# Optimization experiments

Measured on AMD Instinct MI355X. Metric: run time of the kernel, lower is better.

## Reference

```python
import math
import jax, jax.numpy as jnp
from jax import lax

D_MODEL = 2048
BATCH = 4
SEQ = 2048
DEPTH = 1
DEC_BATCH = 16
DEC_SEQ = 16

CHUNK = 64
N_META = 16
PROMPT_PAD = (-N_META) % CHUNK
RW_HEAD = 64
RW_DIM = D_MODEL // 2
RW_HEADS = RW_DIM // RW_HEAD
RW_DECAY_LORA = 96
RW_AAA_LORA = 96
RW_GATE_LORA = 256
RW_SHIFT_COLS = 3 * RW_DIM + RW_DECAY_LORA + RW_AAA_LORA + RW_GATE_LORA
RW_SPLITS = (RW_DIM, 2 * RW_DIM, 3 * RW_DIM, 3 * RW_DIM + RW_DECAY_LORA, 3 * RW_DIM + RW_DECAY_LORA + RW_AAA_LORA)
RW_GN_EPS = 64e-5
SSM_HEAD = 64
SSM_DIM = D_MODEL
SSM_HEADS = SSM_DIM // SSM_HEAD
SSM_GROUPS = 4
SSM_HPG = SSM_HEADS // SSM_GROUPS
SSM_STATE = 128
CONV_W = 4
CONV_DIM = SSM_DIM + 2 * SSM_GROUPS * SSM_STATE
RMS_EPS = 1e-5
N_IN = RW_SHIFT_COLS + SSM_DIM + CONV_DIM + SSM_HEADS + 2 * D_MODEL
IN_SPLITS = (RW_SHIFT_COLS, RW_SHIFT_COLS + SSM_DIM, RW_SHIFT_COLS + SSM_DIM + CONV_DIM, RW_SHIFT_COLS + SSM_DIM + CONV_DIM + SSM_HEADS)
D_FF = 5632
LN_EPS = 1e-5
ALPHA = (2 * DEPTH) ** 0.25
BETA = (8 * DEPTH) ** -0.25


def layer_norm(x, g, b):
    xf = x.astype(jnp.float32)
    mu = jnp.mean(xf, axis=-1, keepdims=True)
    var = jnp.mean(jnp.square(xf - mu), axis=-1, keepdims=True)
    return ((xf - mu) * lax.rsqrt(var + LN_EPS) * g + b).astype(x.dtype)


def swiglu(x, w_gu, w_dn):
    g, u = jnp.split(x @ w_gu, 2, axis=-1)
    return (jax.nn.silu(g) * u) @ w_dn


def token_shift(p, hist, mu):
    prev = jnp.concatenate([hist.astype(p.dtype), p[:, :-1]], axis=1)
    return p + (prev - p) * mu, p[:, -1:]


def causal_dwconv(u, hist, w, b):
    l = u.shape[1]
    full = jnp.concatenate([hist.astype(u.dtype), u], axis=1)
    out = b + sum(full[:, i:i + l] * w[i] for i in range(CONV_W))
    return out, full[:, l:]


def rwkv7_mix(p_rw, shift_hist, wkv0, rw_mu, rw_w0, rw_w2, rw_a0, rw_a2, rw_g2, rw_kk, rw_ka, rw_rk, rw_gn_w, rw_gn_b):
    f32 = jnp.float32
    ps, new_shift = token_shift(p_rw, shift_hist, rw_mu)
    r, k, v, wd, ad, gd = jnp.split(ps, RW_SPLITS, axis=-1)
    b, l = r.shape[:2]
    w_log = -jax.nn.softplus(-(rw_w0 + jnp.tanh(wd) @ rw_w2).astype(f32)) - 0.5
    decay = jnp.exp(-jnp.exp(w_log))
    a = jax.nn.sigmoid((rw_a0 + ad @ rw_a2).astype(f32))
    g = jax.nn.sigmoid(gd) @ rw_g2
    hd = lambda t: t.reshape(b, l, RW_HEADS, RW_HEAD).astype(f32)
    r, k, v, decay, a = hd(r), hd(k), hd(v), hd(decay), hd(a)
    kk = k * rw_kk
    kk = kk / jnp.maximum(jnp.linalg.norm(kk, axis=-1, keepdims=True), 1e-12)
    k = k * (1.0 + (a - 1.0) * rw_ka)

    def step(S, inp):
        r_t, w_t, k_t, v_t, kk_t, a_t = inp
        sa = jnp.einsum('bhvk,bhk->bhv', S, -kk_t)
        S = S * w_t[:, :, None, :] + sa[..., None] * (kk_t * a_t)[:, :, None, :] + v_t[..., None] * k_t[:, :, None, :]
        return S, jnp.einsum('bhvk,bhk->bhv', S, r_t)

    tm = lambda t: jnp.moveaxis(t, 1, 0)
    wkv_t, y = lax.scan(step, wkv0.astype(f32), (tm(r), tm(decay), tm(k), tm(v), tm(kk), tm(a)))
    y = jnp.moveaxis(y, 0, 1)
    mu = jnp.mean(y, axis=-1, keepdims=True)
    var = jnp.mean(jnp.square(y - mu), axis=-1, keepdims=True)
    yn = ((y - mu) * lax.rsqrt(var + RW_GN_EPS)).reshape(b, l, RW_DIM) * rw_gn_w + rw_gn_b
    bonus = (jnp.sum(r * k * rw_rk, axis=-1, keepdims=True) * v).reshape(b, l, RW_DIM)
    out = ((yn + bonus) * g).astype(p_rw.dtype)
    return out, new_shift, wkv_t.astype(wkv0.dtype)


def ssd_scan(x, dt, a, bm, cm, h0, chunk):
    b, l = x.shape[:2]
    nc = l // chunk
    x = x.reshape(b, nc, chunk, SSM_GROUPS, SSM_HPG, SSM_HEAD)
    dt = dt.reshape(b, nc, chunk, SSM_GROUPS, SSM_HPG)
    bm = bm.reshape(b, nc, chunk, SSM_GROUPS, SSM_STATE)
    cm = cm.reshape(b, nc, chunk, SSM_GROUPS, SSM_STATE)
    acs = jnp.cumsum(dt * a.reshape(SSM_GROUPS, SSM_HPG), axis=2)
    xdt = x * dt[..., None]
    causal = jnp.tril(jnp.ones((chunk, chunk), dtype=bool))[:, :, None, None]
    seg = acs[:, :, :, None] - acs[:, :, None, :]
    lmat = jnp.exp(jnp.where(causal, seg, -jnp.inf))
    cb = jnp.einsum('bcign,bcjgn->bcijg', cm, bm)
    y_diag = jnp.einsum('bcijgh,bcjghp->bcighp', cb[..., None] * lmat, xdt)
    to_end = jnp.exp(acs[:, :, -1:] - acs)
    states = jnp.einsum('bcjgn,bcjghp->bcghpn', bm, xdt * to_end[..., None])
    chunk_decay = jnp.exp(acs[:, :, -1])

    def carry(h, inp):
        st, dec = inp
        return h * dec[..., None, None] + st, h

    h0g = h0.reshape(b, SSM_GROUPS, SSM_HPG, SSM_HEAD, SSM_STATE)
    h_t, h_in = lax.scan(carry, h0g, (jnp.moveaxis(states, 1, 0), jnp.moveaxis(chunk_decay, 1, 0)))
    h_in = jnp.moveaxis(h_in, 0, 1)
    y_off = jnp.einsum('bcign,bcghpn->bcighp', cm, h_in) * jnp.exp(acs)[..., None]
    y = (y_diag + y_off).reshape(b, l, SSM_HEADS, SSM_HEAD)
    return y, h_t.reshape(b, SSM_HEADS, SSM_HEAD, SSM_STATE)


def mamba2_mix(p_z, p_xbc, p_dt, conv_hist, ssm0, pad, chunk, conv_w, conv_b, dt_bias, a_log, d_skip, ssm_norm_w):
    f32 = jnp.float32
    xbc, new_conv = causal_dwconv(p_xbc, conv_hist, conv_w, conv_b)
    xbc = jax.nn.silu(xbc)
    xs, bm, cm = jnp.split(xbc, (SSM_DIM, SSM_DIM + SSM_GROUPS * SSM_STATE), axis=-1)
    b, l = xs.shape[:2]
    dt = jax.nn.softplus((p_dt + dt_bias).astype(f32))
    a = -jnp.exp(a_log.astype(f32))
    xh = xs.reshape(b, l, SSM_HEADS, SSM_HEAD).astype(f32)
    bm = bm.reshape(b, l, SSM_GROUPS, SSM_STATE).astype(f32)
    cm = cm.reshape(b, l, SSM_GROUPS, SSM_STATE).astype(f32)
    padf = lambda t: jnp.pad(t, ((0, 0), (pad, 0)) + ((0, 0),) * (t.ndim - 2))
    y, ssm_t = ssd_scan(padf(xh), padf(dt), a, padf(bm), padf(cm), ssm0.astype(f32), chunk)
    y = y[:, pad:] + xh * d_skip[:, None]
    y = y.reshape(b, l, SSM_DIM) * jax.nn.silu(p_z.astype(f32))
    yg = y.reshape(b, l, SSM_GROUPS, SSM_DIM // SSM_GROUPS)
    yg = yg * lax.rsqrt(jnp.mean(jnp.square(yg), axis=-1, keepdims=True) + RMS_EPS)
    out = (yg.reshape(b, l, SSM_DIM) * ssm_norm_w).astype(p_z.dtype)
    return out, new_conv, ssm_t.astype(ssm0.dtype)


def trunk_layer(x, shift_hist, wkv0, conv_hist, ssm0, pad, chunk, lw):
    x = layer_norm(ALPHA * x + 0.5 * swiglu(x, lw['ffn1_gu'], lw['ffn1_dn']), lw['ln1_g'], lw['ln1_b'])
    proj = x @ lw['w_in']
    p_rw, p_z, p_xbc, p_dt, p_gate = jnp.split(proj, IN_SPLITS, axis=-1)
    y_rw, new_shift, wkv_t = rwkv7_mix(p_rw, shift_hist, wkv0, lw['rw_mu'], lw['rw_w0'], lw['rw_w2'], lw['rw_a0'], lw['rw_a2'], lw['rw_g2'], lw['rw_kk'], lw['rw_ka'], lw['rw_rk'], lw['rw_gn_w'], lw['rw_gn_b'])
    y_ssm, new_conv, ssm_t = mamba2_mix(p_z, p_xbc, p_dt, conv_hist, ssm0, pad, chunk, lw['conv_w'], lw['conv_b'], lw['dt_bias'], lw['a_log'], lw['d_skip'], lw['ssm_norm_w'])
    g_a, g_b = jnp.split(jax.nn.sigmoid(p_gate + lw['b_gate']), 2, axis=-1)
    merged = g_a * (y_rw @ lw['w_rw_out']) + g_b * (y_ssm @ lw['w_ssm_out'])
    x = layer_norm(ALPHA * x + merged @ lw['w_out'], lw['ln2_g'], lw['ln2_b'])
    x = layer_norm(ALPHA * x + 0.5 * swiglu(x, lw['ffn2_gu'], lw['ffn2_dn']), lw['ln3_g'], lw['ln3_b'])
    return x, new_shift, wkv_t, new_conv, ssm_t


def setup_inputs(seed: int = 0) -> dict:
    key = jax.random.key(seed)
    ks = iter(jax.random.split(key, 64))

    def nrm(shape, scale):
        return jax.random.normal(next(ks), shape, jnp.float32) * scale

    def unif(shape, lo, hi):
        return jax.random.uniform(next(ks), shape, jnp.float32, lo, hi)

    L = DEPTH
    dt0 = jnp.exp(unif((L, SSM_HEADS), math.log(1e-3), math.log(1e-1)))
    return {
        'x_prompt': nrm((BATCH, SEQ, D_MODEL), 1.0),
        'x_sample': nrm((DEC_BATCH, DEC_SEQ, D_MODEL), 1.0),
        'state_rwkv_shift': nrm((L, DEC_BATCH, 1, RW_SHIFT_COLS), 1.0),
        'state_wkv': nrm((L, DEC_BATCH, RW_HEADS, RW_HEAD, RW_HEAD), 0.3),
        'state_conv': nrm((L, DEC_BATCH, CONV_W - 1, CONV_DIM), 1.0),
        'state_ssm': nrm((L, DEC_BATCH, SSM_HEADS, SSM_HEAD, SSM_STATE), 0.1),
        'meta_tokens': nrm((N_META, D_MODEL), 1.0),
        'ffn1_gu': nrm((L, D_MODEL, 2 * D_FF), D_MODEL ** -0.5),
        'ffn1_dn': nrm((L, D_FF, D_MODEL), BETA * D_FF ** -0.5),
        'ln1_g': 1.0 + nrm((L, D_MODEL), 0.02),
        'ln1_b': nrm((L, D_MODEL), 0.02),
        'w_in': nrm((L, D_MODEL, N_IN), D_MODEL ** -0.5),
        'b_gate': nrm((L, 2 * D_MODEL), 0.1),
        'rw_mu': unif((L, RW_SHIFT_COLS), 0.0, 1.0),
        'rw_w0': unif((L, RW_DIM), -6.0, -1.0),
        'rw_w2': nrm((L, RW_DECAY_LORA, RW_DIM), 0.1 * RW_DECAY_LORA ** -0.5),
        'rw_a0': nrm((L, RW_DIM), 0.1),
        'rw_a2': nrm((L, RW_AAA_LORA, RW_DIM), RW_AAA_LORA ** -0.5),
        'rw_g2': nrm((L, RW_GATE_LORA, RW_DIM), RW_GATE_LORA ** -0.5),
        'rw_kk': 0.85 + nrm((L, RW_HEADS, RW_HEAD), 0.02),
        'rw_ka': 1.0 + nrm((L, RW_HEADS, RW_HEAD), 0.02),
        'rw_rk': nrm((L, RW_HEADS, RW_HEAD), 0.1),
        'rw_gn_w': 1.0 + nrm((L, RW_DIM), 0.02),
        'rw_gn_b': nrm((L, RW_DIM), 0.02),
        'conv_w': nrm((L, CONV_W, CONV_DIM), CONV_W ** -0.5),
        'conv_b': nrm((L, CONV_DIM), 0.02),
        'dt_bias': dt0 + jnp.log(-jnp.expm1(-dt0)),
        'a_log': jnp.log(unif((L, SSM_HEADS), 1.0, 16.0)),
        'd_skip': 1.0 + nrm((L, SSM_HEADS), 0.1),
        'ssm_norm_w': 1.0 + nrm((L, SSM_DIM), 0.02),
        'w_rw_out': nrm((L, RW_DIM, D_MODEL), RW_DIM ** -0.5),
        'w_ssm_out': nrm((L, SSM_DIM, D_MODEL), SSM_DIM ** -0.5),
        'w_out': nrm((L, D_MODEL, D_MODEL), BETA * D_MODEL ** -0.5),
        'ln2_g': 1.0 + nrm((L, D_MODEL), 0.02),
# ... rest of the reference not shown
```

## Files before the change

### kernel.hip

```cpp
#include <hip/hip_runtime.h>
#include <hip/hip_cooperative_groups.h>
#include <cstdio>
#include <cstdint>
namespace cg = cooperative_groups;

#ifndef MK_SINGLE_LAUNCH
#define MK_SINGLE_LAUNCH 1
#endif

namespace pg8 {
#define PG8_LAS __attribute__((address_space(3)))
typedef unsigned short bf16_t;
typedef short bf16x8 __attribute__((ext_vector_type(8)));
typedef float f32x4 __attribute__((ext_vector_type(4)));
typedef unsigned u32x4 __attribute__((ext_vector_type(4)));
constexpr int BM = 256, BK = 64, HALF = 128, HTB = HALF * BK * 2  , STAGE_BYTES = 8 * HTB, NXCD = 8, WGM = 8;

__host__ __device__ __forceinline__ int lds_byte(int r, int c) { const int st = (r >> 4) * 2 + (c >> 5), rr = r & 15, cc = c & 31, ob = rr * 64 + cc * 2; return st * 1024 + (ob ^ (((ob >> 9) & 1) << 5)); }
__host__ __device__ __forceinline__ void stage_rc(int b, int& R, int& C) { const int st = b / 1024, sb = b % 1024, swz = sb ^ (((sb >> 9) & 1) << 5); R = (st >> 1) * 16 + swz / 64; C = (st & 1) * 32 + (swz % 64) / 2; }
__host__ __device__ __forceinline__ int perm32(int rho) { const int n = rho >> 4, i = rho & 15; return 8 * (i >> 2) + 4 * n + (i & 3); }

struct Unit { int pm, pn; };
struct Gemm { const bf16_t* A; const bf16_t* Bt; int M, N, K; };

// ... 341 lines not shown
        const int cc = lane & 7;
#pragma unroll
        for (int j = 0; j < 4; ++j) { const int n = (lane >> 3) + 8 * j; const LAS float* s = scr + (8 * cc) * 33 + n;
            u32x4 o; o.x = pk2(s[0 * 33], s[1 * 33]); o.y = pk2(s[2 * 33], s[3 * 33]); o.z = pk2(s[4 * 33], s[5 * 33]); o.w = pk2(s[6 * 33], s[7 * 33]);
            *(u32x4*)(WT + (size_t)(n0 + n) * K + k0 + 8 * cc) = o; }
        asm volatile("s_waitcnt lgkmcnt(0)" ::: "memory");
    }
}
__device__ __forceinline__ void build_lorat(const Params& p, const Ctx& c) {
    bf16* LT = (bf16*)(p.ws + WS_LORAT); const float* w2 = PIN(I_W2); const float* a2 = PIN(I_A2); const float* g2 = PIN(I_G2);
    const int gt = blockIdx.x * 512 + c.tid, ngt = gridDim.x * 512;
    for (int idx = gt; idx < 3072 * 512; idx += ngt) { const int k = idx / 3072, n = idx - k * 3072; float v = 0.f;
        if (n < 1024) { if (k < 96) v = w2[k * 1024 + n]; }
        else if (n < 2048) { if (k >= 96 && k < 192) v = a2[(k - 96) * 1024 + (n - 1024)]; }
        else { if (k >= 256) v = g2[(k - 256) * 1024 + (n - 2048)]; }
        LT[(size_t)n * 512 + k] = (bf16)(pk2(v, 0.f) & 0xffffu); }
}
template <bool FINAL> __device__ __forceinline__ void phase_ln(const Params& p, const Ctx& c, const float* gam, const float* bet) {
    const float* PRE = (const float*)(p.ws + WS_PRE); bf16* XB = (bf16*)(p.ws + WS_XB);
    f32x4 gv[8], bv[8];
#pragma unroll
    for (int j = 0; j < 8; ++j) { gv[j] = ((const f32x4*)gam)[c.lane + 64 * j]; bv[j] = ((const f32x4*)bet)[c.lane + 64 * j]; }
    for (int row = c.gw; row < MROWS; row += c.ngw) {
        float* yo = nullptr; if (FINAL) { yo = yrow_ptr(p, row); if (!yo) continue; }
        const f32x4* src = (const f32x4*)(PRE + (size_t)row * D); f32x4 v[8]; float s = 0.f;
#pragma unroll
        for (int j = 0; j < 8; ++j) { v[j] = src[c.lane + 64 * j]; s += (v[j][0] + v[j][1]) + (v[j][2] + v[j][3]); }
        const float mean = wave_sum(s) * (1.f / D); float q = 0.f;
#pragma unroll
        for (int j = 0; j < 8; ++j) { v[j] = v[j] - mean; q += (v[j][0] * v[j][0] + v[j][1] * v[j][1]) + (v[j][2] * v[j][2] + v[j][3] * v[j][3]); }
        const float rstd = 1.f / sqrtf(wave_sum(q) * (1.f / D) + LN_EPS);
#pragma unroll
        for (int j = 0; j < 8; ++j) { const f32x4 o = v[j] * rstd * gv[j] + bv[j];
            if (FINAL) ((f32x4*)yo)[c.lane + 64 * j] = o;
            else { u32x2 w; w.x = pk2(o[0], o[1]); w.y = pk2(o[2], o[3]); ((u32x2*)(XB + (size_t)row * D))[c.lane + 64 * j] = w; } }
    }
}
__device__ __forceinline__ void phase_prep1(const Params& p, const Ctx& c) {
    const bf16* PRW = (const bf16*)(p.ws + WS_PRW); const bf16* XBC = (const bf16*)(p.ws + WS_XBC); bf16* AL = (bf16*)(p.ws + WS_ALORA); const float* mu = PIN(I_MU);
    for (int row = c.gw; row < MROWS; row += c.ngw) {
        bf16* al = AL + (size_t)row * 512;
        if (row_is_pad(row)) {
#pragma unroll
            for (int i = 0; i < 8; ++i) al[c.lane + 64 * i] = 0; continue; }
        const bf16* cur = PRW + (size_t)row * PRW_LD; const bf16* prv = nullptr; const float* prvf = nullptr;
        if (row < MP) { if ((row % LP) != PADR) prv = cur - PRW_LD; }
        else { const int s = row - MP; if ((s & 15) != 0) prv = cur - PRW_LD; else prvf = PIN(I_SSH) + (size_t)(s >> 4) * SHC; }
#pragma unroll
        for (int i = 0; i < 7; ++i) { const int col = 3072 + c.lane + 64 * i; const float pc = bf2f(cur[col]); const float pp = prv ? bf2f(prv[col]) : (prvf ? prvf[col] : 0.f);
            const float ps = pc + (pp - pc) * mu[col]; const int lc = c.lane + 64 * i;
            if (lc < 96) al[lc] = (bf16)(pk2(tanhf(ps), 0.f) & 0xffffu);
            else if (lc < 192) al[lc] = (bf16)(pk2(ps, 0.f) & 0xffffu);
            else al[256 + (lc - 192)] = (bf16)(pk2(sigm(ps), 0.f) & 0xffffu); }
        al[192 + c.lane] = 0;
    }
    const int gt = blockIdx.x * 512 + c.tid, ngt = gridDim.x * 512;
    for (int i = gt; i < NB * SHC; i += ngt) { const int b = i / SHC, col = i - b * SHC; p.out[O_PSH + i] = bf2f(PRW[(size_t)(b * LP + LP - 1) * PRW_LD + col]); }
    for (int i = gt; i < SB * SHC; i += ngt) { const int b = i / SHC, col = i - b * SHC; p.out[O_SSH + i] = bf2f(PRW[(size_t)(MP + b * SS + SS - 1) * PRW_LD + col]); }
    for (int i = gt; i < NB * 3 * CONVD; i += ngt) { const int b = i / (3 * CONVD), r = (i / CONVD) % 3, col = i % CONVD; p.out[O_PCONV + i] = bf2f(XBC[(size_t)(b * LP + LP - 3 + r) * XBC_LD + col]); }
    for (int i = gt; i < SB * 3 * CONVD; i += ngt) { const int b = i / (3 * CONVD), r = (i / CONVD) % 3, col = i % CONVD; p.out[O_SCONV + i] = bf2f(XBC[(size_t)(MP + b * SS + SS - 3 + r) * XBC_LD + col]); }
}
__device__ __forceinline__ float sum16(float v) { v += __shfl_xor(v, 1); v += __shfl_xor(v, 2); v += __shfl_xor(v, 4); v += __shfl_xor(v, 8); return v; }
__device__ __forceinline__ void ld4bf(const bf16* ptr, float (&o)[4]) { const u32x2 w = *(const u32x2*)ptr; o[0] = bflo(w.x); o[1] = bfhi(w.x); o[2] = bflo(w.y); o[3] = bfhi(w.y); }
__device__ __forceinline__ void st4bf(bf16* ptr, const float (&v)[4]) { u32x2 w; w.x = pk2(v[0], v[1]); w.y = pk2(v[2], v[3]); *(u32x2*)ptr = w; }
__device__ __forceinline__ void shifted4(const bf16* cur, const bf16* prv, const float* prvf, int col, const float* mu, float (&o)[4]) {
    float pc[4], pp[4]; ld4bf(cur + col, pc);
    if (prv) ld4bf(prv + col, pp); else if (prvf) { const f32x4 t = *(const f32x4*)(prvf + col); pp[0] = t[0]; pp[1] = t[1]; pp[2] = t[2]; pp[3] = t[3]; } else { pp[0] = pp[1] = pp[2] = pp[3] = 0.f; }
    const f32x4 m = *(const f32x4*)(mu + col);
#pragma unroll
    for (int j = 0; j < 4; ++j) o[j] = pc[j] + (pp[j] - pc[j]) * m[j];
}
__device__ __forceinline__ void phase_prep2(const Params& p, const Ctx& c) {
    const bf16* PRW = (const bf16*)(p.ws + WS_PRW); bf16* R = (bf16*)(p.ws + WS_R); bf16* KP = (bf16*)(p.ws + WS_KP); bf16* V = (bf16*)(p.ws + WS_V); bf16* KK = (bf16*)(p.ws + WS_KK); bf16* BB = (bf16*)(p.ws + WS_BB);
    float* SBON = (float*)(p.ws + WS_SBON); const float* mu = PIN(I_MU);
    const int t4 = c.tid & 255, ch = 4 * t4, head = t4 >> 4;
    const f32x4 wkk = *(const f32x4*)(PIN(I_KK) + ch), wka = *(const f32x4*)(PIN(I_KA) + ch), wrk = *(const f32x4*)(PIN(I_RK) + ch);
    for (int row = blockIdx.x * 2 + (c.tid >> 8); row < MROWS; row += gridDim.x * 2) {
        if (row_is_pad(row)) continue;
        const bf16* cur = PRW + (size_t)row * PRW_LD; const bf16* prv = nullptr; const float* prvf = nullptr;
        if (row < MP) { if ((row % LP) != PADR) prv = cur - PRW_LD; }
        else { const int s = row - MP; if ((s & 15) != 0) prv = cur - PRW_LD; else prvf = PIN(I_SSH) + (size_t)(s >> 4) * SHC; }
        float r[4], k[4], v[4], a[4];
        shifted4(cur, prv, prvf, ch, mu, r); shifted4(cur, prv, prvf, 1024 + ch, mu, k); shifted4(cur, prv, prvf, 2048 + ch, mu, v);
        ld4bf(BB + (size_t)row * RWD + ch, a);
        float kk[4], ss = 0.f;
#pragma unroll
        for (int j = 0; j < 4; ++j) { kk[j] = k[j] * wkk[j]; ss += kk[j] * kk[j]; }
        ss = sum16(ss); const float inv = 1.f / fmaxf(sqrtf(ss), 1e-12f);
        float kp[4], bb[4], sb = 0.f;
#pragma unroll
        for (int j = 0; j < 4; ++j) { kk[j] *= inv; kp[j] = k[j] * (1.f + (a[j] - 1.f) * wka[j]); bb[j] = kk[j] * a[j]; sb += r[j] * kp[j] * wrk[j]; }
        sb = sum16(sb);
        const size_t o = (size_t)row * RWD + ch;
        st4bf(R + o, r); st4bf(KP + o, kp); st4bf(V + o, v); st4bf(KK + o, kk); st4bf(BB + o, bb);
        if ((t4 & 15) == 0) SBON[(size_t)row * RWH + head] = sb;
    }
}
__device__ __forceinline__ void phase_post(const Params& p, const Ctx& c) {
    const float* YRAW = p.out; const bf16* V = (const bf16*)(p.ws + WS_V); const bf16* G = (const bf16*)(p.ws + WS_GBUF); const float* SBON = (const float*)(p.ws + WS_SBON); bf16* YRW = (bf16*)(p.ws + WS_YRW);
    { const int t4 = c.tid & 255, ch = 4 * t4, head = t4 >> 4;
      const f32x4 gw = *(const f32x4*)(PIN(I_GNW) + ch), gb = *(const f32x4*)(PIN(I_GNB) + ch);
      for (int row = blockIdx.x * 2 + (c.tid >> 8); row < MROWS; row += gridDim.x * 2) {
        const size_t o = (size_t)row * RWD + ch;
        if (row_is_pad(row)) { u32x2 z; z.x = 0; z.y = 0; *(u32x2*)(YRW + o) = z; continue; }
        const f32x4 y = *(const f32x4*)(YRAW + o); float v[4], g[4]; ld4bf(V + o, v); ld4bf(G + o, g);
        const float mean = sum16((y[0] + y[1]) + (y[2] + y[3])) * (1.f / 64.f);
        float d[4], q = 0.f;
#pragma unroll
        for (int j = 0; j < 4; ++j) { d[j] = y[j] - mean; q += d[j] * d[j]; }
        const float rstd = 1.f / sqrtf(sum16(q) * (1.f / 64.f) + GN_EPS); const float sb = SBON[(size_t)row * RWH + head];
        float ov[4];
#pragma unroll
        for (int j = 0; j < 4; ++j) ov[j] = (d[j] * rstd * gw[j] + gb[j] + sb * v[j]) * g[j];
        st4bf(YRW + o, ov);
      } }
    { bf16* Z = (bf16*)(p.ws + WS_Z); const float* nw = PIN(I_NORMW);
      for (int it = c.gw; it < MROWS * 4; it += c.ngw) { const int row = it >> 2, g = it & 3; bf16* ptr = Z + (size_t)row * Z_LD + g * 512 + c.lane * 8;
        const u32x4 w = *(const u32x4*)ptr; float v[8] = {bflo(w.x), bfhi(w.x), bflo(w.y), bfhi(w.y), bflo(w.z), bfhi(w.z), bflo(w.w), bfhi(w.w)};
        float ss = 0.f;
#pragma unroll
        for (int j = 0; j < 8; ++j) ss += v[j] * v[j];
        const float rs = 1.f / sqrtf(wave_sum(ss) * (1.f / 512.f) + RMS_EPS);
        const f32x4 n0 = *(const f32x4*)(nw + g * 512 + c.lane * 8), n1 = *(const f32x4*)(nw + g * 512 + c.lane * 8 + 4);
        u32x4 o; o.x = pk2(v[0] * rs * n0[0], v[1] * rs * n0[1]); o.y = pk2(v[2] * rs * n0[2], v[3] * rs * n0[3]); o.z = pk2(v[4] * rs * n1[0], v[5] * rs * n1[1]); o.w = pk2(v[6] * rs * n1[2], v[7] * rs * n1[3]);
        *(u32x4*)ptr = o; } }
}

constexpr int SC_CH = 32;
constexpr int SC_BUF = 6 * SC_CH * 64 * 4;
__device__ __forceinline__ float dpp_sum8(float x) {
    x += __builtin_bit_cast(float, __builtin_amdgcn_update_dpp(0, __builtin_bit_cast(int, x), 0xB1, 0xF, 0xF, true));
    x += __builtin_bit_cast(float, __builtin_amdgcn_update_dpp(0, __builtin_bit_cast(int, x), 0x4E, 0xF, 0xF, true));
    x += __builtin_bit_cast(float, __builtin_amdgcn_update_dpp(0, __builtin_bit_cast(int, x), 0x141, 0xF, 0xF, true));
    return x;
}
__device__ __forceinline__ void scan_stage(const Params& p, const Ctx& c, LAS float* buf, int row0, int h, int steps, int lt  ) {
    const int i = lt >> 3, ch0 = (lt & 7) * 8;
    if (i < steps) {
        const size_t o = (size_t)(row0 + i) * RWD + h * 64 + ch0;
        const u32x4 wr = *(const u32x4*)((const bf16*)(p.ws + WS_R) + o), wk = *(const u32x4*)((const bf16*)(p.ws + WS_KP) + o), wv = *(const u32x4*)((const bf16*)(p.ws + WS_V) + o),
                    wkk = *(const u32x4*)((const bf16*)(p.ws + WS_KK) + o), wb = *(const u32x4*)((const bf16*)(p.ws + WS_BB) + o);
        const f32x4 d0 = *(const f32x4*)((const float*)(p.ws + WS_WDEC) + o), d1 = *(const f32x4*)((const float*)(p.ws + WS_WDEC) + o + 4);
        LAS f32x4* dst = (LAS f32x4*)(buf + i * 64 + ch0);
#define SC_PUT(arr, V_) do { dst[(arr) * (SC_CH * 16)] = (f32x4){bflo(V_.x), bfhi(V_.x), bflo(V_.y), bfhi(V_.y)}; dst[(arr) * (SC_CH * 16) + 1] = (f32x4){bflo(V_.z), bfhi(V_.z), bflo(V_[3]), bfhi(V_[3])}; } while (0)
        SC_PUT(0, wr); dst[1 * (SC_CH * 16)] = d0; dst[1 * (SC_CH * 16) + 1] = d1; SC_PUT(2, wk); SC_PUT(3, wkk); SC_PUT(4, wb); SC_PUT(5, wv);
#undef SC_PUT
    }
}
__device__ __forceinline__ void rwkv_scan_unit(const Params& p, const Ctx& c, int s, int h, int hf) {
    const bool prompt = s < NB; const int row_base = prompt ? s * LP + PADR : MP + (s - NB) * SS; const int T = prompt ? TP : SS;
    const int nch = (T + SC_CH - 1) / SC_CH;
    LAS float* buf0 = (LAS float*)c.lds; LAS float* buf1 = (LAS float*)(c.lds + SC_BUF);
    const bool comp = c.wave < 4; const int lane = c.lane, ks = lane & 7, vrow = 32 * hf + 8 * (c.wave & 3) + (lane >> 3);
    float S[8];
#pragma unroll
    for (int j = 0; j < 8; ++j) S[j] = 0.f;
    if (comp && !prompt) { const float* st = PIN(I_SWKV) + (((size_t)(s - NB) * RWH + h) * 64 + vrow) * 64 + ks * 8;
        const f32x4 a = *(const f32x4*)st, b = *(const f32x4*)(st + 4); S[0] = a[0]; S[1] = a[1]; S[2] = a[2]; S[3] = a[3]; S[4] = b[0]; S[5] = b[1]; S[6] = b[2]; S[7] = b[3]; }
    __syncthreads();
    scan_stage(p, c, buf0, row_base, h, T < SC_CH ? T : SC_CH, c.tid & 255);
    __syncthreads();
    float* yout = p.out;
    for (int cix = 0; cix < nch; ++cix) {
        LAS float* cur = (cix & 1) ? buf1 : buf0; LAS float* nxt = (cix & 1) ? buf0 : buf1;
        const int t0 = cix * SC_CH; const int steps = (T - t0) < SC_CH ? (T - t0) : SC_CH;
        if (!comp) { if (cix + 1 < nch) { const int t1 = t0 + SC_CH; scan_stage(p, c, nxt, row_base + t1, h, (T - t1) < SC_CH ? (T - t1) : SC_CH, c.tid - 256); } }
        else {
            const LAS float* bR = cur + ks * 8;
            f32x4 r0, r1, w0, w1, k0, k1, q0, q1, b0, b1; float vv;
#define SC_LOAD(i) do { const LAS float* bp = bR + (i) * 64; r0 = *(const LAS f32x4*)bp; r1 = *(const LAS f32x4*)(bp + 4); w0 = *(const LAS f32x4*)(bp + SC_CH * 64); w1 = *(const LAS f32x4*)(bp + SC_CH * 64 + 4); \
        k0 = *(const LAS f32x4*)(bp + 2 * SC_CH * 64); k1 = *(const LAS f32x4*)(bp + 2 * SC_CH * 64 + 4); q0 = *(const LAS f32x4*)(bp + 3 * SC_CH * 64); q1 = *(const LAS f32x4*)(bp + 3 * SC_CH * 64 + 4); \
        b0 = *(const LAS f32x4*)(bp + 4 * SC_CH * 64); b1 = *(const LAS f32x4*)(bp + 4 * SC_CH * 64 + 4); vv = cur[5 * SC_CH * 64 + (i) * 64 + vrow]; } while (0)
            SC_LOAD(0);
            for (int i = 0; i < steps; ++i) {
                const f32x4 cr0 = r0, cr1 = r1, cw0 = w0, cw1 = w1, ck0 = k0, ck1 = k1, cq0 = q0, cq1 = q1, cb0 = b0, cb1 = b1; const float cv = vv;
                const int in = (i + 1 < steps) ? i + 1 : i; SC_LOAD(in);
                float pa = S[0] * cq0[0] + S[1] * cq0[1], pb = S[2] * cq0[2] + S[3] * cq0[3]; pa += S[4] * cq1[0] + S[5] * cq1[1]; pb += S[6] * cq1[2] + S[7] * cq1[3];
                const float sa = -dpp_sum8(pa + pb);
                S[0] = S[0] * cw0[0] + (sa * cb0[0] + cv * ck0[0]); S[1] = S[1] * cw0[1] + (sa * cb0[1] + cv * ck0[1]); S[2] = S[2] * cw0[2] + (sa * cb0[2] + cv * ck0[2]); S[3] = S[3] * cw0[3] + (sa * cb0[3] + cv * ck0[3]);
                S[4] = S[4] * cw1[0] + (sa * cb1[0] + cv * ck1[0]); S[5] = S[5] * cw1[1] + (sa * cb1[1] + cv * ck1[1]); S[6] = S[6] * cw1[2] + (sa * cb1[2] + cv * ck1[2]); S[7] = S[7] * cw1[3] + (sa * cb1[3] + cv * ck1[3]);
                float ya = S[0] * cr0[0] + S[1] * cr0[1], yb = S[2] * cr0[2] + S[3] * cr0[3]; ya += S[4] * cr1[0] + S[5] * cr1[1]; yb += S[6] * cr1[2] + S[7] * cr1[3];
                const float y = dpp_sum8(ya + yb);
                if (ks == 0) yout[(size_t)(row_base + t0 + i) * RWD + h * 64 + vrow] = y;
            }
#undef SC_LOAD
        }
        __syncthreads();
    }
    if (comp) { float* so = p.out + (prompt ? O_PWKV + (((size_t)s * RWH + h) * 64 + vrow) * 64 : O_SWKV + (((size_t)(s - NB) * RWH + h) * 64 + vrow) * 64) + ks * 8;
        *(f32x4*)so = (f32x4){S[0], S[1], S[2], S[3]}; *(f32x4*)(so + 4) = (f32x4){S[4], S[5], S[6], S[7]}; }
}

constexpr int SD_RAW = 0, SD_G = 0, SD_CM = 43008, SD_BM = 60416, SD_HB = 77824, SD_BT = 95232, SD_XT = 113664, SD_XD = 122880, SD_XC = 132096, SD_DT = 141312, SD_ACS = 141568;
constexpr int RAW_LD = 320, CM_LD = 136, BT_LD = 72, XT_LD = 72;
__device__ __forceinline__ f32x4 mfma16(bf16x8 a, bf16x8 b, f32x4 c) { return __builtin_amdgcn_mfma_f32_16x16x32_bf16(a, b, c, 0, 0, 0); }
__device__ __forceinline__ void ssd_unit(const Params& p, const Ctx& c, int s, int hd) {
    const bool prompt = s < NB; const int row_base = prompt ? s * LP : MP + (s - NB) * SS; const int nchunks = prompt ? LP / 64 : 1; const int g = hd >> 3;
    const int tid = c.tid, lane = c.lane, w = c.wave, fr = lane & 15, fq = lane >> 4;
    const bf16* XBC = (const bf16*)(p.ws + WS_XBC); const bf16* PRW = (const bf16*)(p.ws + WS_PRW); bf16* Z = (bf16*)(p.ws + WS_Z);
    LAS bf16* RAW = (LAS bf16*)(c.lds + SD_RAW); LAS bf16* Gm = (LAS bf16*)(c.lds + SD_G); LAS bf16* CM = (LAS bf16*)(c.lds + SD_CM); LAS bf16* BM = (LAS bf16*)(c.lds + SD_BM); LAS bf16* HB = (LAS bf16*)(c.lds + SD_HB);
    LAS bf16* BT = (LAS bf16*)(c.lds + SD_BT); LAS bf16* XT = (LAS bf16*)(c.lds + SD_XT); LAS bf16* XD = (LAS bf16*)(c.lds + SD_XD); LAS bf16* XC = (LAS bf16*)(c.lds + SD_XC);
    LAS float* DT = (LAS float*)(c.lds + SD_DT); LAS float* ACS = (LAS float*)(c.lds + SD_ACS);
    const float* convw = PIN(I_CONVW); const float* convb = PIN(I_CONVB);
    const int xp = tid & 63, xch = hd * 64 + xp; float xw[4], xb = convb[xch];
#pragma unroll
    for (int i = 0; i < 4; ++i) xw[i] = convw[i * CONVD + xch];
    const int bn = tid & 127, bch = 2048 + g * 128 + bn, cch = 2560 + g * 128 + bn; float bw[4], cw[4], bb = convb[bch], cb = convb[cch];
#pragma unroll
    for (int i = 0; i < 4; ++i) { bw[i] = convw[i * CONVD + bch]; cw[i] = convw[i * CONVD + cch]; }
    const float dtb = PIN(I_DTB)[hd], aneg = -__expf(PIN(I_ALOG)[hd]), dsk = PIN(I_DSKIP)[hd];
    const int hpt = w & 3, hnt0 = (w >> 2) * 4;
    f32x4 hacc[4];
#pragma unroll
    for (int j = 0; j < 4; ++j) hacc[j] = (f32x4){0.f, 0.f, 0.f, 0.f};
    if (!prompt) { const float* st = PIN(I_SSSM) + ((size_t)(s - NB) * SSMH + hd) * 64 * 128;
#pragma unroll
        for (int j = 0; j < 4; ++j)
#pragma unroll
            for (int r = 0; r < 4; ++r) hacc[j][r] = st[(size_t)(hpt * 16 + fq * 4 + r) * 128 + (hnt0 + j) * 16 + fr]; }
    const int yit = w >> 1, ypt0 = (w & 1) * 2;
    __syncthreads();
    for (int cix = 0; cix < nchunks; ++cix) {
        for (int idx = tid; idx < 67 * 40; idx += 512) { const int rr = idx / 40, cc = idx - rr * 40; const int q = cix * 64 + rr - 3;
            const int col = cc < 8 ? hd * 64 + cc * 8 : (cc < 24 ? 2048 + g * 128 + (cc - 8) * 8 : 2560 + g * 128 + (cc - 24) * 8);
            u32x4 v = (u32x4){0u, 0u, 0u, 0u};
            if (prompt) { if (q >= PADR) v = *(const u32x4*)(XBC + (size_t)(row_base + q) * XBC_LD + col); }
            else { if (q >= 0 && q < SS) v = *(const u32x4*)(XBC + (size_t)(row_base + q) * XBC_LD + col);
                   else if (q < 0) { const float* hs = PIN(I_SCONV) + ((size_t)(s - NB) * 3 + (3 + q)) * CONVD + col; const f32x4 a = *(const f32x4*)hs, b = *(const f32x4*)(hs + 4);
                       v.x = pk2(a[0], a[1]); v.y = pk2(a[2], a[3]); v.z = pk2(b[0], b[1]); v.w = pk2(b[2], b[3]); } }
            *(LAS u32x4*)(RAW + rr * RAW_LD + cc * 8) = v; }
        if (w == 0) { const int q = cix * 64 + lane; const bool valid = prompt ? (q >= PADR) : (q < SS);
            float dtv = 0.f; if (valid) dtv = softplus_(bf2f(PRW[(size_t)(row_base + q) * PRW_LD + SHC + hd]) + dtb);
            float a = dtv * aneg;
#pragma unroll
            for (int o = 1; o < 64; o <<= 1) { const float t = __shfl_up(a, o); if (lane >= o) a += t; }
            DT[lane] = dtv; ACS[lane] = a; }
#pragma unroll
        for (int j = 0; j < 4; ++j)
#pragma unroll
            for (int r = 0; r < 4; ++r) HB[(hpt * 16 + fq * 4 + r) * CM_LD + (hnt0 + j) * 16 + fr] = (bf16)(pk2(hacc[j][r], 0.f) & 0xffffu);
        __syncthreads();
        const float acs_end = ACS[63];
#pragma unroll 2
        for (int i = 0; i < 8; ++i) { const int t = (tid >> 6) + 8 * i; const int q = cix * 64 + t; const bool valid = prompt ? (q >= PADR) : (q < SS);
            float a = xb;
#pragma unroll
            for (int k = 0; k < 4; ++k) a += bf2f(RAW[(t + k) * RAW_LD + xp]) * xw[k];
            a = valid ? silu_(a) : 0.f; const float xdt = a * DT[t];
            XC[t * XT_LD + xp] = (bf16)(pk2(a, 0.f) & 0xffffu); XT[xp * XT_LD + t] = (bf16)(pk2(xdt, 0.f) & 0xffffu); XD[xp * XT_LD + t] = (bf16)(pk2(xdt * __expf(acs_end - ACS[t]), 0.f) & 0xffffu); }
#pragma unroll 2
        for (int i = 0; i < 16; ++i) { const int t = (tid >> 7) + 4 * i; const int q = cix * 64 + t; const bool valid = prompt ? (q >= PADR) : (q < SS);
            float a = bb, b = cb;
#pragma unroll
            for (int k = 0; k < 4; ++k) { a += bf2f(RAW[(t + k) * RAW_LD + 64 + bn]) * bw[k]; b += bf2f(RAW[(t + k) * RAW_LD + 192 + bn]) * cw[k]; }
            a = valid ? silu_(a) : 0.f; b = valid ? silu_(b) : 0.f;
            const bf16 ab = (bf16)(pk2(a, 0.f) & 0xffffu); BM[t * CM_LD + bn] = ab; BT[bn * BT_LD + t] = ab; CM[t * CM_LD + bn] = (bf16)(pk2(b, 0.f) & 0xffffu); }
        __syncthreads();
        f32x4 yacc[2];
        { f32x4 cbacc[2] = {(f32x4){0.f, 0.f, 0.f, 0.f}, (f32x4){0.f, 0.f, 0.f, 0.f}}; yacc[0] = cbacc[0]; yacc[1] = cbacc[0];
#pragma unroll
          for (int kk = 0; kk < 4; ++kk) { const bf16x8 af = *(const LAS bf16x8*)(CM + (yit * 16 + fr) * CM_LD + kk * 32 + fq * 8);
#pragma unroll
              for (int j = 0; j < 2; ++j) { const bf16x8 bfm = *(const LAS bf16x8*)(BM + ((ypt0 + j) * 16 + fr) * CM_LD + kk * 32 + fq * 8); cbacc[j] = mfma16(af, bfm, cbacc[j]);
                  const bf16x8 hf = *(const LAS bf16x8*)(HB + ((ypt0 + j) * 16 + fr) * CM_LD + kk * 32 + fq * 8); yacc[j] = mfma16(af, hf, yacc[j]); } }
#pragma unroll
          for (int j = 0; j < 2; ++j)
#pragma unroll
              for (int r = 0; r < 4; ++r) { const int i = yit * 16 + fq * 4 + r, jj = (ypt0 + j) * 16 + fr; const float ai = ACS[i];
                  const float gv = (jj <= i) ? cbacc[j][r] * __expf(ai - ACS[jj]) : 0.f; Gm[i * XT_LD + jj] = (bf16)(pk2(gv, 0.f) & 0xffffu);
                  yacc[j][r] *= __expf(ai); } }
        { const float cd = __expf(acs_end);
#pragma unroll
          for (int j = 0; j < 4; ++j) hacc[j] = hacc[j] * cd;
#pragma unroll
          for (int kk = 0; kk < 2; ++kk) { const bf16x8 af = *(const LAS bf16x8*)(XD + (hpt * 16 + fr) * XT_LD + kk * 32 + fq * 8);
#pragma unroll
              for (int j = 0; j < 4; ++j) { const bf16x8 bfm = *(const LAS bf16x8*)(BT + ((hnt0 + j) * 16 + fr) * BT_LD + kk * 32 + fq * 8); hacc[j] = mfma16(af, bfm, hacc[j]); } } }
        __syncthreads();
#pragma unroll
        for (int kk = 0; kk < 2; ++kk) { const bf16x8 af = *(const LAS bf16x8*)(Gm + (yit * 16 + fr) * XT_LD + kk * 32 + fq * 8);
#pragma unroll
            for (int j = 0; j < 2; ++j) { const bf16x8 bfm = *(const LAS bf16x8*)(XT + ((ypt0 + j) * 16 + fr) * XT_LD + kk * 32 + fq * 8); yacc[j] = mfma16(af, bfm, yacc[j]); } }
#pragma unroll
        for (int j = 0; j < 2; ++j)
#pragma unroll
            for (int r = 0; r < 4; ++r) { const int i = yit * 16 + fq * 4 + r, pp = (ypt0 + j) * 16 + fr; const int q = cix * 64 + i;
                if (prompt || q < SS) { bf16* zp = Z + (size_t)(row_base + q) * Z_LD + hd * 64 + pp;
                    const float yv = (yacc[j][r] + bf2f(XC[i * XT_LD + pp]) * dsk) * bf2f(*zp); *zp = (bf16)(pk2(yv, 0.f) & 0xffffu); } }
        __syncthreads();
    }
    { float* so = p.out + (prompt ? O_PSSM + ((size_t)s * SSMH + hd) * 64 * 128 : O_SSSM + ((size_t)(s - NB) * SSMH + hd) * 64 * 128);
#pragma unroll
      for (int j = 0; j < 4; ++j)
#pragma unroll
          for (int r = 0; r < 4; ++r) so[(size_t)(hpt * 16 + fq * 4 + r) * 128 + (hnt0 + j) * 16 + fr] = hacc[j][r]; }
}
__device__ __forceinline__ void phase_mixers(const Params& p, const Ctx& c) {
    for (int u = blockIdx.x; u < 1280; u += gridDim.x) {
        int kind, s, h, hf = 0;
        if (u < 128) { kind = 0; s = (u >> 1) / RWH; h = (u >> 1) % RWH; hf = u & 1; }
        else if (u < 256) { kind = 1; s = (u - 128) / SSMH; h = (u - 128) % SSMH; }
        else if (u < 768) { const int v = u - 256; kind = 0; s = NB + (v >> 1) / RWH; h = (v >> 1) % RWH; hf = v & 1; }
        else { const int v = u - 768; kind = 1; s = NB + v / SSMH; h = v % SSMH; }
        if (kind == 0) rwkv_scan_unit(p, c, s, h, hf); else ssd_unit(p, c, s, h);
    }
}

__device__ __forceinline__ bool setup_gemm(const Params& p, int ph, pg8::Gemm& g, pg8::EpiGen& E) {
    unsigned char* ws = p.ws;
    E.o0 = nullptr; E.o1 = nullptr; E.o2 = nullptr; E.i0 = nullptr; E.i1 = nullptr; E.f0 = nullptr; E.f1 = nullptr; E.alpha = 0.f; E.scale = 0.f; E.mode = 0; E.PERM = false;
    switch (ph) {
    case 1: case 14: g.A = (const bf16*)(ws + WS_XB); g.Bt = (const bf16*)(ws + WS_GUT); g.M = MROWS; g.N = 2 * FF; g.K = D; E.mode = pg8::EM_SWIGLU; E.PERM = true; E.o0 = ws + WS_ACT; return true;
    case 2: case 15: g.A = (const bf16*)(ws + WS_ACT); g.Bt = (const bf16*)(ws + WS_DNT); g.M = MROWS; g.N = D; g.K = FF; E.mode = pg8::EM_RESID; E.o0 = ws + WS_PRE; E.i0 = ws + WS_XB; E.alpha = ALPHA; E.scale = 0.5f; return true;
    case 4: g.A = (const bf16*)(ws + WS_XB); g.Bt = (const bf16*)(ws + WS_WINT); g.M = MROWS; g.N = NINP; g.K = D; E.mode = pg8::EM_WIN; E.PERM = true; E.o0 = ws + WS_PRW; E.f0 = PIN(I_BGATE); return true;
    case 6: g.A = (const bf16*)(ws + WS_ALORA); g.Bt = (const bf16*)(ws + WS_LORAT); g.M = MROWS; g.N = 3072; g.K = 512; E.mode = pg8::EM_LORA; E.o0 = ws + WS_WDEC; E.o1 = ws + WS_BB; E.o2 = ws + WS_GBUF; E.f0 = PIN(I_W0); E.f1 = PIN(I_A0); return true;
    case 10: g.A = (const bf16*)(ws + WS_YRW); g.Bt = (const bf16*)(ws + WS_RWOT); g.M = MROWS; g.N = D; g.K = RWD; E.mode = pg8::EM_M1; E.o0 = ws + WS_T1; E.i0 = ws + WS_GATE; return true;
    case 11: g.A = (const bf16*)(ws + WS_Z); g.Bt = (const bf16*)(ws + WS_SSMOT); g.M = MROWS; g.N = D; g.K = D; E.mode = pg8::EM_M2; E.PERM = true; E.o0 = ws + WS_MERGED; E.i0 = ws + WS_GATE; E.i1 = ws + WS_T1; return true;
    case 12: g.A = (const bf16*)(ws + WS_MERGED); g.Bt = (const bf16*)(ws + WS_WOT); g.M = MROWS; g.N = D; g.K = D; E.mode = pg8::EM_RESID; E.o0 = ws + WS_PRE; E.i0 = ws + WS_XB; E.alpha = ALPHA; E.scale = 1.0f; return true;
    default: return false;
    }
}

template <int PH> __device__ __forceinline__ void run_gemm(const Params& p, const Ctx& c) {
    pg8::Gemm g; pg8::EpiGen E; setup_gemm(p, PH, g, E);
    pg8::StaticOrder S; S.init(g.M, g.N, (int)gridDim.x, (int)blockIdx.x);
    pg8::gemm_phase<pg8::EpiGen, pg8::StaticOrder, true, true>(c.lds, g, S, E);
}
__global__ void __launch_bounds__(512, 2) mega_fwd(Params p) {
    extern __shared__ __attribute__((aligned(16))) unsigned char lds_raw[];
    const int lo = p.ph_lo, hi = p.ph_hi;
#define MKCTX Ctx c; { int t_ = threadIdx.x; asm volatile("" : "+v"(t_)); c.tid = t_; c.lane = t_ & 63; c.wave = __builtin_amdgcn_readfirstlane(t_ >> 6); c.gw = blockIdx.x * 8 + c.wave; c.ngw = gridDim.x * 8; c.lds = (LAS unsigned char*)lds_raw; }
#define IN(k) (lo <= (k) && (k) < hi)
#define SEAM(k) do { if (lo <= (k) && (k) + 1 < hi) cg::this_grid().sync(); } while (0)
#if !defined(EXP_SKIP_0)
    if (IN(0)) { MKCTX
        phase_convert_x(p, c);
        transpose_w(PIN(I_GU1), D, 2 * FF, (bf16*)(p.ws + WS_GUT), 2 * FF, MAP_GU, c);
        transpose_w(PIN(I_DN1), FF, D, (bf16*)(p.ws + WS_DNT), D, MAP_ID, c);
        transpose_w(PIN(I_RWO), RWD, D, (bf16*)(p.ws + WS_RWOT), D, MAP_ID, c);
        transpose_w(PIN(I_SSMO), D, D, (bf16*)(p.ws + WS_SSMOT), D, MAP_ID, c);
        transpose_w(PIN(I_WO), D, D, (bf16*)(p.ws + WS_WOT), D, MAP_ID, c);
        build_lorat(p, c);
    }
#endif
    SEAM(0);
    if (IN(1)) { MKCTX run_gemm<1>(p, c); }
    SEAM(1);
    if (IN(2)) { MKCTX run_gemm<2>(p, c); }
    SEAM(2);
#if !defined(EXP_SKIP_3)
    if (IN(3)) { MKCTX phase_ln<false>(p, c, PIN(I_LN1G), PIN(I_LN1B)); transpose_w(PIN(I_WIN), D, 12768, (bf16*)(p.ws + WS_WINT), NINP, MAP_WIN, c); }
#endif
    SEAM(3);
    if (IN(4)) { MKCTX run_gemm<4>(p, c); }
    SEAM(4);
#if !defined(EXP_SKIP_5)
    if (IN(5)) { MKCTX phase_prep1(p, c); }
#endif
    SEAM(5);
    if (IN(6)) { MKCTX run_gemm<6>(p, c); }
    SEAM(6);
#if !defined(EXP_SKIP_7)
    if (IN(7)) { MKCTX phase_prep2(p, c); }
#endif
    SEAM(7);
#if !defined(EXP_SKIP_8)
    if (IN(8)) { MKCTX phase_mixers(p, c); }
#endif
    SEAM(8);
#if !defined(EXP_SKIP_9)
    if (IN(9)) { MKCTX phase_post(p, c); }
#endif
    SEAM(9);
    if (IN(10)) { MKCTX run_gemm<10>(p, c); }
    SEAM(10);
    if (IN(11)) { MKCTX run_gemm<11>(p, c); }
    SEAM(11);
    if (IN(12)) { MKCTX run_gemm<12>(p, c); }
    SEAM(12);
#if !defined(EXP_SKIP_13)
    if (IN(13)) { MKCTX phase_ln<false>(p, c, PIN(I_LN2G), PIN(I_LN2B)); transpose_w(PIN(I_GU2), D, 2 * FF, (bf16*)(p.ws + WS_GUT), 2 * FF, MAP_GU, c); transpose_w(PIN(I_DN2), FF, D, (bf16*)(p.ws + WS_DNT), D, MAP_ID, c); }
#endif
    SEAM(13);
    if (IN(14)) { MKCTX run_gemm<14>(p, c); }
    SEAM(14);
    if (IN(15)) { MKCTX run_gemm<15>(p, c); }
    SEAM(15);
#if !defined(EXP_SKIP_16)
    if (IN(16)) { MKCTX phase_ln<true>(p, c, PIN(I_LN3G), PIN(I_LN3B)); }
#endif
#undef IN
#undef MKCTX
#undef SEAM
}

extern "C" void kernel_launch(void* const* d_in, const int* in_sizes, int n_in, void* d_out, int out_size, void* d_ws, size_t ws_size, hipStream_t stream) {
    static int grid = 0;
    if (!grid) {
        if (n_in != N_IN || (size_t)out_size != O_END || ws_size < WS_END) { fprintf(stderr, "kernel_launch: unexpected shapes (n_in %d, out %d, ws %zu)\n", n_in, out_size, ws_size); grid = -1; return; }
        int dev = 0, cus = 0, per_cu = 0;
        hipGetDevice(&dev); hipDeviceGetAttribute(&cus, hipDeviceAttributeMultiprocessorCount, dev);
        hipFuncSetAttribute((const void*)mega_fwd, hipFuncAttributeMaxDynamicSharedMemorySize, LDS_BYTES);
        hipOccupancyMaxActiveBlocksPerMultiprocessor(&per_cu, (const void*)mega_fwd, 512, LDS_BYTES);
        if (per_cu < 1) { fprintf(stderr, "kernel_launch: occupancy query says %d blocks per CU\n", per_cu); per_cu = 1; }
        grid = cus;
    }
    if (grid < 0) return;
    Params p{};
    for (int i = 0; i < N_IN; ++i) p.in[i] = (const float*)d_in[i];
    p.out = (float*)d_out; p.ws = (unsigned char*)d_ws;
#if MK_SINGLE_LAUNCH
    p.ph_lo = 0; p.ph_hi = NPHASE;
    void* args[] = {&p};
    hipError_t e = hipLaunchCooperativeKernel((const void*)mega_fwd, dim3(grid), dim3(512), args, LDS_BYTES, stream);
    if (e != hipSuccess) fprintf(stderr, "cooperative launch failed: %s (grid %d)\n", hipGetErrorString(e), grid);
#else
    for (int ph = 0; ph < NPHASE; ++ph) { p.ph_lo = ph; p.ph_hi = ph + 1; hipLaunchKernelGGL(mega_fwd, dim3(grid), dim3(512), LDS_BYTES, stream, p); }
#endif
}
```

Baseline: 3.200 ms.

## Replace cooperative grid syncs with hierarchical per-XCD atomic barrier

Swaps the cooperative-groups grid sync between phases (all but the first seam) for a two-level barrier. Blocks first count in per-XCD counters, and one leader per XCD then meets the others at a top-level counter. The aim is to cut the cost of the 16 device-wide synchronisations per launch by keeping most atomic traffic local to each chiplet. The barrier needs its counters zeroed before every launch, so a memset of the first 16 KB of workspace is added, along with timeout escape hatches. Probe macros for repeating or skipping phases are also added but are off by default.

New measurement: 2.870 ms. 10.3% less time.

```diff
diff --git a/kernel.hip b/kernel.hip
--- a/kernel.hip
+++ b/kernel.hip
@@ -667,7 +667,13 @@
         else if (u < 256) { kind = 1; s = (u - 128) / SSMH; h = (u - 128) % SSMH; }
         else if (u < 768) { const int v = u - 256; kind = 0; s = NB + (v >> 1) / RWH; h = (v >> 1) % RWH; hf = v & 1; }
         else { const int v = u - 768; kind = 1; s = NB + v / SSMH; h = v % SSMH; }
-        if (kind == 0) rwkv_scan_unit(p, c, s, h, hf); else ssd_unit(p, c, s, h);
+#if defined(PROBE_SCAN2)
+        for (int rep_ = 0; rep_ < (kind == 0 ? 2 : 1); ++rep_)
+#endif
+#if defined(PROBE_NOSSD)
+        if (kind == 0)
+#endif
+        { if (kind == 0) rwkv_scan_unit(p, c, s, h, hf); else ssd_unit(p, c, s, h); }
     }
 }
 
@@ -686,6 +692,77 @@
     }
 }
 
+#ifndef MK_XCD_BARRIER
+#define MK_XCD_BARRIER 1
+#endif
+#define XB_TMO      128
+#define XB_XCNT(j)  (256  + 64 * (j))
+#define XB_XSUB(j)  (1280 + 64 * (j))
+#define XB_XGEN(j)  (2304 + 64 * (j))
+#define XB_TOP      3328
+#define XB_TOPGEN   3392
+#define XCD_BAR_WORDS 3456
+#define XB_SPIN_CAP (1u << 18)
+
+__device__ __forceinline__ unsigned xb_ld(unsigned* p)              { return __hip_atomic_load(p, __ATOMIC_RELAXED, __HIP_MEMORY_SCOPE_AGENT); }
+__device__ __forceinline__ unsigned xb_add(unsigned* p, unsigned v) { return __hip_atomic_fetch_add(p, v, __ATOMIC_RELAXED, __HIP_MEMORY_SCOPE_AGENT); }
+__device__ __forceinline__ unsigned xb_xcc_id() { return (unsigned)__builtin_amdgcn_s_getreg((3 << 11) | 20) & 0xFu; }
+#define XB_SPIN(cond, bar) do { unsigned _sp = 0; while (cond) { __builtin_amdgcn_s_sleep(1); \
+    if ((++_sp & 255u) == 0u) { if (xb_ld(&(bar)[XB_TMO])) break; if (_sp > XB_SPIN_CAP) { atomicAdd(&(bar)[XB_TMO], 1u); break; } } } } while (0)
+
+struct XcdBarrier {
+    unsigned* bar; unsigned x;
+    volatile LAS unsigned* st;
+};
+
+__device__ __forceinline__ XcdBarrier xcd_barrier_post(unsigned* bar, volatile LAS unsigned* st) {
+    XcdBarrier b; b.bar = bar; b.x = xb_xcc_id(); b.st = st;
+    if (threadIdx.x == 0) (void)xb_add(&bar[XB_XCNT(b.x)], 1u);
+    return b;
+}
+__device__ __forceinline__ void xcd_barrier_complete(unsigned* bar, unsigned x, unsigned& nloc, unsigned& nx) {
+    const unsigned G = gridDim.x * gridDim.y * gridDim.z;
+    unsigned sum, cnt, mine, sp = 0u;
+    for (;;) {
+        sum = 0u; cnt = 0u; mine = 0u;
+#pragma unroll
+        for (unsigned j = 0; j < 16; ++j) { const unsigned c = xb_ld(&bar[XB_XCNT(j)]); sum += c; cnt += (c > 0u) ? 1u : 0u; mine = (j == x) ? c : mine; }
+        if (sum == G) break;
+        __builtin_amdgcn_s_sleep(1);
+        if ((++sp & 255u) == 0u) { if (xb_ld(&bar[XB_TMO])) break; if (sp > XB_SPIN_CAP) { atomicAdd(&bar[XB_TMO], 1u); break; } }
+    }
+    nloc = mine > 0u ? mine : 1u; nx = cnt > 0u ? cnt : 1u;
+}
+
+__device__ __forceinline__ void xcd_barrier(const XcdBarrier& b) {
+    asm volatile("s_waitcnt vmcnt(0)" ::: "memory");
+    __syncthreads();
+    if (threadIdx.x == 0) {
+        unsigned* bar = b.bar;
+        __builtin_amdgcn_s_waitcnt(0);
+        unsigned nloc = b.st[0], nx = b.st[1];
+        if (nloc == 0u) { xcd_barrier_complete(bar, b.x, nloc, nx); b.st[0] = nloc; b.st[1] = nx; }
+        const unsigned old = xb_add(&bar[XB_XSUB(b.x)], 1u);
+        const unsigned gen = old / nloc;
+        if (old + 1u == (gen + 1u) * nloc) {
+            __builtin_amdgcn_fence(__ATOMIC_RELEASE, "agent");
+            asm volatile("s_waitcnt vmcnt(0)" ::: "memory");
+            const unsigned og = xb_add(&bar[XB_TOP], 1u);
+            const unsigned tg = og / nx;
+            if (og + 1u == (tg + 1u) * nx) xb_add(&bar[XB_TOPGEN], 1u);
+            else XB_SPIN(xb_ld(&bar[XB_TOPGEN]) == tg, bar);
+            __builtin_amdgcn_fence(__ATOMIC_ACQUIRE, "agent");
+            xb_add(&bar[XB_XGEN(b.x)], 1u);
+            asm volatile("s_waitcnt vmcnt(0)" ::: "memory");
+        } else {
+            XB_SPIN(xb_ld(&bar[XB_XGEN(b.x)]) == gen, bar);
+            __builtin_amdgcn_fence(__ATOMIC_ACQUIRE, "agent");
+            asm volatile("s_waitcnt vmcnt(0)" ::: "memory");
+        }
+    }
+    __syncthreads();
+}
+
 template <int PH> __device__ __forceinline__ void run_gemm(const Params& p, const Ctx& c) {
     pg8::Gemm g; pg8::EpiGen E; setup_gemm(p, PH, g, E);
     pg8::StaticOrder S; S.init(g.M, g.N, (int)gridDim.x, (int)blockIdx.x);
@@ -696,64 +773,41 @@
     const int lo = p.ph_lo, hi = p.ph_hi;
 #define MKCTX Ctx c; { int t_ = threadIdx.x; asm volatile("" : "+v"(t_)); c.tid = t_; c.lane = t_ & 63; c.wave = __builtin_amdgcn_readfirstlane(t_ >> 6); c.gw = blockIdx.x * 8 + c.wave; c.ngw = gridDim.x * 8; c.lds = (LAS unsigned char*)lds_raw; }
 #define IN(k) (lo <= (k) && (k) < hi)
+#if MK_XCD_BARRIER
+    { volatile LAS unsigned* st = (volatile LAS unsigned*)((LAS unsigned char*)lds_raw + LDS_BYTES - 64); if (threadIdx.x < 2) st[threadIdx.x] = 0u; __syncthreads(); }
+    const XcdBarrier xbar = xcd_barrier_post((unsigned*)p.ws, (volatile LAS unsigned*)((LAS unsigned char*)lds_raw + LDS_BYTES - 64));
+#define SEAM(k) do { if (lo <= (k) && (k) + 1 < hi) { if ((k) == 0) cg::this_grid().sync(); else xcd_barrier(xbar); } } while (0)
+#else
 #define SEAM(k) do { if (lo <= (k) && (k) + 1 < hi) cg::this_grid().sync(); } while (0)
-#if !defined(EXP_SKIP_0)
-    if (IN(0)) { MKCTX
-        phase_convert_x(p, c);
+#endif
+#ifndef PROBE_DOUBLE
+#define PROBE_DOUBLE 0
+#endif
+#define PH(k, ...) do { if (IN(k)) { { MKCTX __VA_ARGS__ } if (((PROBE_DOUBLE >> (k)) & 1) != 0) { cg::this_grid().sync(); { MKCTX __VA_ARGS__ } } } SEAM(k); } while (0)
+    PH(0, phase_convert_x(p, c);
         transpose_w(PIN(I_GU1), D, 2 * FF, (bf16*)(p.ws + WS_GUT), 2 * FF, MAP_GU, c);
         transpose_w(PIN(I_DN1), FF, D, (bf16*)(p.ws + WS_DNT), D, MAP_ID, c);
         transpose_w(PIN(I_RWO), RWD, D, (bf16*)(p.ws + WS_RWOT), D, MAP_ID, c);
         transpose_w(PIN(I_SSMO), D, D, (bf16*)(p.ws + WS_SSMOT), D, MAP_ID, c);
         transpose_w(PIN(I_WO), D, D, (bf16*)(p.ws + WS_WOT), D, MAP_ID, c);
-        build_lorat(p, c);
-    }
-#endif
-    SEAM(0);
-    if (IN(1)) { MKCTX run_gemm<1>(p, c); }
-    SEAM(1);
-    if (IN(2)) { MKCTX run_gemm<2>(p, c); }
-    SEAM(2);
-#if !defined(EXP_SKIP_3)
-    if (IN(3)) { MKCTX phase_ln<false>(p, c, PIN(I_LN1G), PIN(I_LN1B)); transpose_w(PIN(I_WIN), D, 12768, (bf16*)(p.ws + WS_WINT), NINP, MAP_WIN, c); }
-#endif
-    SEAM(3);
-    if (IN(4)) { MKCTX run_gemm<4>(p, c); }
-    SEAM(4);
-#if !defined(EXP_SKIP_5)
-    if (IN(5)) { MKCTX phase_prep1(p, c); }
-#endif
-    SEAM(5);
-    if (IN(6)) { MKCTX run_gemm<6>(p, c); }
-    SEAM(6);
-#if !defined(EXP_SKIP_7)
-    if (IN(7)) { MKCTX phase_prep2(p, c); }
-#endif
-    SEAM(7);
-#if !defined(EXP_SKIP_8)
-    if (IN(8)) { MKCTX phase_mixers(p, c); }
-#endif
-    SEAM(8);
-#if !defined(EXP_SKIP_9)
-    if (IN(9)) { MKCTX phase_post(p, c); }
-#endif
-    SEAM(9);
-    if (IN(10)) { MKCTX run_gemm<10>(p, c); }
-    SEAM(10);
-    if (IN(11)) { MKCTX run_gemm<11>(p, c); }
-    SEAM(11);
-    if (IN(12)) { MKCTX run_gemm<12>(p, c); }
-    SEAM(12);
-#if !defined(EXP_SKIP_13)
-    if (IN(13)) { MKCTX phase_ln<false>(p, c, PIN(I_LN2G), PIN(I_LN2B)); transpose_w(PIN(I_GU2), D, 2 * FF, (bf16*)(p.ws + WS_GUT), 2 * FF, MAP_GU, c); transpose_w(PIN(I_DN2), FF, D, (bf16*)(p.ws + WS_DNT), D, MAP_ID, c); }
-#endif
-    SEAM(13);
-    if (IN(14)) { MKCTX run_gemm<14>(p, c); }
-    SEAM(14);
-    if (IN(15)) { MKCTX run_gemm<15>(p, c); }
-    SEAM(15);
-#if !defined(EXP_SKIP_16)
-    if (IN(16)) { MKCTX phase_ln<true>(p, c, PIN(I_LN3G), PIN(I_LN3B)); }
-#endif
+        build_lorat(p, c););
+    PH(1, run_gemm<1>(p, c););
+    PH(2, run_gemm<2>(p, c););
+    PH(3, phase_ln<false>(p, c, PIN(I_LN1G), PIN(I_LN1B)); transpose_w(PIN(I_WIN), D, 12768, (bf16*)(p.ws + WS_WINT), NINP, MAP_WIN, c););
+    PH(4, run_gemm<4>(p, c););
+    PH(5, phase_prep1(p, c););
+    PH(6, run_gemm<6>(p, c););
+    PH(7, phase_prep2(p, c););
+    PH(8, phase_mixers(p, c););
+    PH(9, phase_post(p, c););
+    PH(10, run_gemm<10>(p, c););
+    PH(11, run_gemm<11>(p, c););
+    PH(12, run_gemm<12>(p, c););
+    PH(13, phase_ln<false>(p, c, PIN(I_LN2G), PIN(I_LN2B)); transpose_w(PIN(I_GU2), D, 2 * FF, (bf16*)(p.ws + WS_GUT), 2 * FF, MAP_GU, c); transpose_w(PIN(I_DN2), FF, D, (bf16*)(p.ws + WS_DNT), D, MAP_ID, c););
+    PH(14, run_gemm<14>(p, c););
+    PH(15, run_gemm<15>(p, c););
+    PH(16, phase_ln<true>(p, c, PIN(I_LN3G), PIN(I_LN3B)););
+#undef PH
 #undef IN
 #undef MKCTX
 #undef SEAM
@@ -771,6 +825,7 @@
         grid = cus;
     }
     if (grid < 0) return;
+    if (hipMemsetAsync(d_ws, 0, 16384, stream) != hipSuccess) fprintf(stderr, "kernel_launch: memset failed\n");
     Params p{};
     for (int i = 0; i < N_IN; ++i) p.in[i] = (const float*)d_in[i];
     p.out = (float*)d_out; p.ws = (unsigned char*)d_ws;
```
